# Optimization experiments

Measured on AMD Instinct MI355X. Metric: run time of the kernel, lower is better.

## Reference

```python
import jax, jax.numpy as jnp
from jax import lax
import numpy as np

D_MODEL = 1024
BATCH = 8
SEQ = 2048
DEPTH = 1

MEM_LEN = 256
HEAD_DIM = 64
NSA_HEADS = 16
NSA_KV_GROUPS = 4
NSA_HPG = NSA_HEADS // NSA_KV_GROUPS
CMP_LEN = 32
CMP_STRIDE = 16
CMP_HIDDEN = 256
SEL_BLOCK = 64
SEL_TOPK = 8
WINDOW = 512
Q_BLOCK = 128
ROPE_THETA = 500000.0
ROPE_DIM = HEAD_DIM // 4
RNN_WIDTH = D_MODEL
RNN_BLOCKS = 16
RNN_BLOCK_DIM = RNN_WIDTH // RNN_BLOCKS
CONV_WIDTH = 4
RGLRU_C = 8.0
XATTN_HEADS = 4
XATTN_WIDTH = XATTN_HEADS * HEAD_DIM
D_FF = 4 * D_MODEL
N_BRANCHES = 3
RMS_EPS = 1e-6

NSA_Q = NSA_HEADS * HEAD_DIM
NSA_KV = NSA_KV_GROUPS * HEAD_DIM
NSA_GATES = NSA_HEADS * 3
IN_WIDTHS = (NSA_Q, NSA_KV, NSA_KV, NSA_KV, NSA_KV, NSA_KV, NSA_KV, NSA_GATES,
             RNN_WIDTH, RNN_WIDTH, XATTN_WIDTH, N_BRANCHES * D_MODEL)
D_IN = sum(IN_WIDTHS)


def rms_norm(x, g):
    xf = x.astype(jnp.float32)
    y = xf * lax.rsqrt(jnp.mean(xf * xf, axis=-1, keepdims=True) + RMS_EPS)
    return (y * g.astype(jnp.float32)).astype(x.dtype)


def masked_softmax(s, mask):
    s = jnp.where(mask, s.astype(jnp.float32), -jnp.inf)
    m = jnp.max(s, axis=-1, keepdims=True)
    m = jnp.where(jnp.isfinite(m), m, 0.0)
    e = jnp.exp(s - m)
    return e / jnp.maximum(jnp.sum(e, axis=-1, keepdims=True), 1e-30)


def rope_tables(pos):
    inv = 1.0 / (ROPE_THETA ** (jnp.arange(0, ROPE_DIM, 2, dtype=jnp.float32) / ROPE_DIM))
    ang = pos.astype(jnp.float32)[:, None] * inv[None, :]
    return jnp.cos(ang), jnp.sin(ang)


def apply_partial_rope(x, cos, sin):
    half = ROPE_DIM // 2
    xf = x.astype(jnp.float32)
    x1 = xf[..., :half]
    x2 = xf[..., half:ROPE_DIM]
    out = jnp.concatenate([x1 * cos - x2 * sin, x2 * cos + x1 * sin, xf[..., ROPE_DIM:]], axis=-1)
    return out.astype(x.dtype)


def cmp_to_sel_weights(n_cmp, n_sel):
    c0 = np.arange(n_cmp)[:, None] * CMP_STRIDE
    s0 = np.arange(n_sel)[None, :] * SEL_BLOCK
    ov = np.clip(np.minimum(c0 + CMP_LEN, s0 + SEL_BLOCK) - np.maximum(c0, s0), 0, None)
    return (ov / CMP_LEN).astype(np.float32)


def compress_blocks(kv, pos_emb, w1, w2):
    B, G, S, hd = kv.shape
    n_cmp = (S - CMP_LEN) // CMP_STRIDE + 1
    idx = jnp.arange(n_cmp)[:, None] * CMP_STRIDE + jnp.arange(CMP_LEN)[None, :]
    blocks = kv[:, :, idx, :] + pos_emb
    flat = blocks.reshape(B, G, n_cmp, CMP_LEN * hd)
    return jax.nn.gelu(flat @ w1) @ w2


def nsa_mixer(q, k_c, v_c, k_s, v_s, k_w, v_w, gates):
    B, G, Hg, S, hd = q.shape
    n_cmp = k_c.shape[2]
    n_sel = S // SEL_BLOCK
    n_top = min(SEL_TOPK, n_sel)
    nq = S // Q_BLOCK
    scale = HEAD_DIM ** -0.5
    c2s = jnp.asarray(cmp_to_sel_weights(n_cmp, n_sel))
    cmp_end = jnp.arange(n_cmp) * CMP_STRIDE + (CMP_LEN - 1)
    ks_blocks = k_s.reshape(B, G, n_sel, SEL_BLOCK, hd)
    vs_blocks = v_s.reshape(B, G, n_sel, SEL_BLOCK, hd)
    kw_pad = jnp.pad(k_w, ((0, 0), (0, 0), (WINDOW, 0), (0, 0)))
    vw_pad = jnp.pad(v_w, ((0, 0), (0, 0), (WINDOW, 0), (0, 0)))
    bi = jnp.arange(B)[:, None, None, None]
    gi = jnp.arange(G)[None, :, None, None]
    blk_ids = jnp.arange(n_sel)

    def block(args):
        i, q_b, g_b = args
        t = i * Q_BLOCK + jnp.arange(Q_BLOCK)
        s_c = jnp.einsum('bghqd,bgnd->bghqn', q_b, k_c) * scale
        p_c = masked_softmax(s_c, cmp_end[None, :] <= t[:, None])
        o_c = jnp.einsum('bghqn,bgnd->bghqd', p_c.astype(q_b.dtype), v_c)
        imp = jnp.einsum('bghqn,ns->bgqs', p_c, c2s)
        cur = (t // SEL_BLOCK)[:, None]
        forced = (blk_ids == 0) | (blk_ids == cur) | (blk_ids == cur - 1)
        future = blk_ids * SEL_BLOCK > t[:, None]
        imp = jnp.where(forced, jnp.inf, jnp.where(future, -jnp.inf, imp))
        _, idx = lax.top_k(imp, n_top)
        k_g = ks_blocks[bi, gi, idx]
        v_g = vs_blocks[bi, gi, idx]
        key_pos = (idx[..., None] * SEL_BLOCK + jnp.arange(SEL_BLOCK)).reshape(B, G, 1, Q_BLOCK, n_top * SEL_BLOCK)
        s_s = jnp.einsum('bghqd,bgqkld->bghqkl', q_b, k_g).reshape(B, G, Hg, Q_BLOCK, n_top * SEL_BLOCK) * scale
        p_s = masked_softmax(s_s, key_pos <= t[:, None])
        o_s = jnp.einsum('bghqkl,bgqkld->bghqd',
                         p_s.astype(q_b.dtype).reshape(B, G, Hg, Q_BLOCK, n_top, SEL_BLOCK), v_g)
        start = i * Q_BLOCK
        k_b = lax.dynamic_slice_in_dim(kw_pad, start, Q_BLOCK + WINDOW, axis=2)
        v_b = lax.dynamic_slice_in_dim(vw_pad, start, Q_BLOCK + WINDOW, axis=2)
        w_pos = start - WINDOW + jnp.arange(Q_BLOCK + WINDOW)
        mask_w = (w_pos[None, :] <= t[:, None]) & (w_pos[None, :] > t[:, None] - WINDOW)
        s_w = jnp.einsum('bghqd,bgkd->bghqk', q_b, k_b) * scale
        p_w = masked_softmax(s_w, mask_w)
        o_w = jnp.einsum('bghqk,bgkd->bghqd', p_w.astype(q_b.dtype), v_b)
        return g_b[..., 0:1] * o_c + g_b[..., 1:2] * o_s + g_b[..., 2:3] * o_w

    q_blocks = jnp.moveaxis(q.reshape(B, G, Hg, nq, Q_BLOCK, hd), 3, 0)
    g_blocks = jnp.moveaxis(gates.reshape(B, G, Hg, nq, Q_BLOCK, 3), 3, 0)
    out = lax.map(block, (jnp.arange(nq), q_blocks, g_blocks))
    out = jnp.moveaxis(out, 0, 3).reshape(B, G, Hg, S, hd)
    return out.transpose(0, 3, 1, 2, 4).reshape(B, S, G * Hg * hd)


def causal_depthwise_conv(x, w, b):
    S = x.shape[1]
    xp = jnp.pad(x, ((0, 0), (CONV_WIDTH - 1, 0), (0, 0)))
    y = b
    for k in range(CONV_WIDTH):
        y = y + xp[:, k:k + S, :] * w[k]
    return y


def rg_lru(xr, w_a, b_a, w_i, b_i, lam):
    B, S, C = xr.shape
    xb = xr.reshape(B, S, RNN_BLOCKS, RNN_BLOCK_DIM)
    r = jax.nn.sigmoid(jnp.einsum('bsnk,nkj->bsnj', xb, w_a).reshape(B, S, C) + b_a)
    gi = jax.nn.sigmoid(jnp.einsum('bsnk,nkj->bsnj', xb, w_i).reshape(B, S, C) + b_i)
    log_a = -RGLRU_C * r.astype(jnp.float32) * jax.nn.softplus(-lam.astype(jnp.float32))
    a = jnp.exp(log_a)
    mult = jnp.sqrt(-jnp.expm1(2.0 * log_a))
    u = mult * (gi * xr).astype(jnp.float32)

    def combine(c1, c2):
        a1, b1 = c1
        a2, b2 = c2
        return a1 * a2, a2 * b1 + b2

    _, h = lax.associative_scan(combine, (a, u), axis=1)
    return h.astype(xr.dtype)


def cross_attention(q_x, mem, g_mem, w_mem_kv, w_xo):
    B, S, _ = q_x.shape
    M = mem.shape[1]
    q = q_x.reshape(B, S, XATTN_HEADS, HEAD_DIM)
    kv = (rms_norm(mem, g_mem) @ w_mem_kv).reshape(B, M, 2, XATTN_HEADS, HEAD_DIM)
    s = jnp.einsum('bshd,bmhd->bhsm', q, kv[:, :, 0]) * (HEAD_DIM ** -0.5)
    p = jax.nn.softmax(s.astype(jnp.float32), axis=-1).astype(q.dtype)
    o = jnp.einsum('bhsm,bmhd->bshd', p, kv[:, :, 1]).reshape(B, S, XATTN_WIDTH)
    return o @ w_xo


def setup_inputs(seed: int = 0) -> dict:
    key = jax.random.key(seed)
    ks = jax.random.split(key, 32)
    L = DEPTH

    def nrm(k, shape, fan_in):
        return jax.random.normal(k, shape, jnp.float32) * (fan_in ** -0.5)

    def gain(k, shape):
        return 1.0 + 0.02 * jax.random.normal(k, shape, jnp.float32)

    def small(k, shape):
        return 0.02 * jax.random.normal(k, shape, jnp.float32)

    u = jax.random.uniform(ks[20], (L, RNN_WIDTH), jnp.float32, 0.9, 0.999) ** (1.0 / RGLRU_C)
    rg_lambda = jnp.log(u) - jnp.log1p(-u)
    return {
        "x": jax.random.normal(ks[0], (BATCH, SEQ, D_MODEL), jnp.float32),
        "mem": jax.random.normal(ks[1], (BATCH, MEM_LEN, D_MODEL), jnp.float32),
        "g_mix": gain(ks[2], (L, D_MODEL)),
        "w_in": nrm(ks[3], (L, D_MODEL, D_IN), D_MODEL),
        "cmp_pos_k": small(ks[4], (L, CMP_LEN, HEAD_DIM)),
        "cmp_pos_v": small(ks[5], (L, CMP_LEN, HEAD_DIM)),
        "w_cmp_k1": nrm(ks[6], (L, CMP_LEN * HEAD_DIM, CMP_HIDDEN), CMP_LEN * HEAD_DIM),
        "w_cmp_k2": nrm(ks[7], (L, CMP_HIDDEN, HEAD_DIM), CMP_HIDDEN),
        "w_cmp_v1": nrm(ks[8], (L, CMP_LEN * HEAD_DIM, CMP_HIDDEN), CMP_LEN * HEAD_DIM),
        "w_cmp_v2": nrm(ks[9], (L, CMP_HIDDEN, HEAD_DIM), CMP_HIDDEN),
        "conv_w": nrm(ks[10], (L, CONV_WIDTH, RNN_WIDTH), CONV_WIDTH),
        "conv_b": small(ks[11], (L, RNN_WIDTH)),
        "w_rg_a": nrm(ks[12], (L, RNN_BLOCKS, RNN_BLOCK_DIM, RNN_BLOCK_DIM), RNN_BLOCK_DIM),
        "b_rg_a": small(ks[13], (L, RNN_WIDTH)),
        "w_rg_i": nrm(ks[14], (L, RNN_BLOCKS, RNN_BLOCK_DIM, RNN_BLOCK_DIM), RNN_BLOCK_DIM),
        "b_rg_i": small(ks[15], (L, RNN_WIDTH)),
        "rg_lambda": rg_lambda,
        "g_mem": gain(ks[16], (L, D_MODEL)),
        "w_mem_kv": nrm(ks[17], (L, D_MODEL, 2 * XATTN_WIDTH), D_MODEL),
        "w_xo": nrm(ks[18], (L, XATTN_WIDTH, D_MODEL), XATTN_WIDTH),
        "w_o": nrm(ks[19], (L, D_MODEL, D_MODEL), D_MODEL),
        "g_mlp": gain(ks[21], (L, D_MODEL)),
        "w_up": nrm(ks[22], (L, D_MODEL, D_FF), D_MODEL),
        "w_down": nrm(ks[23], (L, D_FF, D_MODEL), D_FF),
        "g_final": gain(ks[24], (D_MODEL,)),
    }


def reference(x, mem, g_mix, w_in, cmp_pos_k, cmp_pos_v, w_cmp_k1, w_cmp_k2, w_cmp_v1, w_cmp_v2,
              conv_w, conv_b, w_rg_a, b_rg_a, w_rg_i, b_rg_i, rg_lambda, g_mem, w_mem_kv, w_xo,
              w_o, g_mlp, w_up, w_down, g_final):
    B, S, D = x.shape
    G, Hg, hd = NSA_KV_GROUPS, NSA_HPG, HEAD_DIM
    offsets = np.cumsum(IN_WIDTHS)[:-1].tolist()
    cos, sin = rope_tables(jnp.arange(S))
    n_cmp = (S - CMP_LEN) // CMP_STRIDE + 1
    cos_c, sin_c = rope_tables(jnp.arange(n_cmp) * CMP_STRIDE + (CMP_LEN - 1))

    def to_groups(t):
        return t.reshape(B, S, G, hd).transpose(0, 2, 1, 3)

    h = x
    for l in range(DEPTH):
        u = rms_norm(h, g_mix[l])
        z = u @ w_in[l]
        (q_n, kc_raw, vc_raw, k_s, v_s, k_w, v_w, nsa_g,
         x_rnn, g_rnn, q_x, merge_g) = jnp.split(z, offsets, axis=-1)

        q = q_n.reshape(B, S, G, Hg, hd).transpose(0, 2, 3, 1, 4)
        q = apply_partial_rope(q, cos, sin)
        k_s = apply_partial_rope(to_groups(k_s), cos, sin)
        k_w = apply_partial_rope(to_groups(k_w), cos, sin)
        k_c = compress_blocks(to_groups(kc_raw), cmp_pos_k[l], w_cmp_k1[l], w_cmp_k2[l])
        k_c = apply_partial_rope(k_c, cos_c, sin_c)
        v_c = compress_blocks(to_groups(vc_raw), cmp_pos_v[l], w_cmp_v1[l], w_cmp_v2[l])
# ... rest of the reference not shown
```

## Files before the change

### kernel.hip

```cpp
#include <hip/hip_runtime.h>
#include <hip/hip_cooperative_groups.h>
#include <cstdint>
#include <cstdio>
namespace cg = cooperative_groups;

#ifndef MULTI
#define MULTI 0
#endif

typedef unsigned short bf16_t;
typedef short bf16x8 __attribute__((ext_vector_type(8)));
typedef float f32x4 __attribute__((ext_vector_type(4)));
typedef __bf16 bfv2 __attribute__((ext_vector_type(2)));
typedef float f32x2 __attribute__((ext_vector_type(2)));
typedef unsigned u32x4 __attribute__((ext_vector_type(4)));
typedef unsigned u32x2 __attribute__((ext_vector_type(2)));
#define DEV __device__ __forceinline__
DEV int opaque_tid() { int t = threadIdx.x & 255; asm volatile("" : "+v"(t)); return t; }
DEV int opaque_tid512() { int t = threadIdx.x; asm volatile("" : "+v"(t)); return t; }
#define MFMA16(a, b, c) __builtin_amdgcn_mfma_f32_16x16x32_bf16((a), (b), (c), 0, 0, 0)

constexpr int T = 16384, S = 2048;
constexpr int ZW = 4480;
constexpr int C_Q = 0, C_KC = 1024, C_VC = 1280, C_KS = 1536, C_KW = 1792, C_XR = 2048, C_GR = 3072, C_QX = 4096, C_G = 4352;
// ... 8 lines not shown
constexpr size_t O_WTXO = O_WTO + (size_t)1024 * 1024 * 2;
constexpr size_t O_WTMKV = O_WTXO + (size_t)1024 * 256 * 2;
constexpr size_t O_WTCK1 = O_WTMKV + (size_t)512 * 1024 * 2;
constexpr size_t O_WTCV1 = O_WTCK1 + (size_t)256 * 2048 * 2;
constexpr size_t O_WAT = O_WTCV1 + (size_t)256 * 2048 * 2;
constexpr size_t O_WIT = O_WAT + (size_t)16 * 64 * 64 * 2;
constexpr size_t O_ROPEC = O_WIT + (size_t)16 * 64 * 64 * 2;
constexpr size_t O_ROPES = O_ROPEC + (size_t)2048 * 8 * 4;
constexpr size_t O_MEMN = O_ROPES + (size_t)2048 * 8 * 4;
constexpr size_t O_MEMK = O_MEMN + (size_t)2048 * 1024 * 2;
constexpr size_t O_MEMVT = O_MEMK + (size_t)2048 * 256 * 2;
constexpr size_t O_HIDK = O_MEMVT + (size_t)2048 * 256 * 2;
constexpr size_t O_HIDV = O_HIDK + (size_t)4096 * 256 * 2;
constexpr size_t O_KC = O_HIDV + (size_t)4096 * 256 * 2;
constexpr size_t O_VCT = O_KC + (size_t)32 * 128 * 64 * 2;
constexpr size_t O_AUX_END = O_VCT + (size_t)32 * 64 * 128 * 2;
static_assert(O_AUX_END <= (size_t)64 << 20, "aux overflow");
constexpr size_t MiB = (size_t)1 << 20;
constexpr size_t W_U = 0, W_ZA = 32 * MiB, W_VST = 172 * MiB, W_VWT = 180 * MiB, W_YX = 188 * MiB, W_Y = 220 * MiB;
constexpr size_t W_H = 32 * MiB, W_VN = 0, W_HID = 96 * MiB;

struct Params {
    const float *x, *mem, *g_mix, *w_in, *cpk, *cpv, *wk1, *wk2, *wv1, *wv2, *conv_w, *conv_b, *w_a, *b_a, *w_i, *b_i, *lam,
        *g_mem, *w_mkv, *w_xo, *w_o, *g_mlp, *w_up, *w_down, *g_final;
    float* out;
    char* ws;
};

DEV float bf2f(bf16_t h) { return __uint_as_float(((unsigned)h) << 16); }
DEV unsigned pk2(float lo, float hi) { f32x2 v = {lo, hi}; bfv2 b = __builtin_convertvector(v, bfv2); return __builtin_bit_cast(unsigned, b); }
DEV bf16_t f2bf(float f) { return (bf16_t)(pk2(f, 0.f) & 0xffffu); }
// ... 76 lines not shown
    const int e = job * 256 + (threadIdx.x & 255);
    const int pos = e >> 3, i = e & 7;
    const double inv = exp(-(double)i * 0.125 * 13.122363377404328);
    const double ang = (double)pos * inv;
    const double kq = rint(ang * 0.6366197723675814);
    const double r = ang - kq * 1.5707963267948966;
    const double r2 = r * r;
    const double sn = r * (1.0 + r2 * (-1.0 / 6 + r2 * (1.0 / 120 + r2 * (-1.0 / 5040 + r2 * (1.0 / 362880 + r2 * (-1.0 / 39916800 + r2 * (1.0 / 6227020800.0)))))));
    const double cs = 1.0 + r2 * (-0.5 + r2 * (1.0 / 24 + r2 * (-1.0 / 720 + r2 * (1.0 / 40320 + r2 * (-1.0 / 3628800 + r2 * (1.0 / 479001600.0))))));
    const int q = ((int)kq) & 3;
    double s_, c_;
    if (q == 0) { s_ = sn; c_ = cs; } else if (q == 1) { s_ = cs; c_ = -sn; } else if (q == 2) { s_ = -sn; c_ = -cs; } else { s_ = -cs; c_ = sn; }
    ct[e] = (float)c_; st[e] = (float)s_;
}

struct ALPlain {
    const bf16_t* A; int lda; int ks;
    const char* base; unsigned off0;
    DEV void init(int row0, int lrow, int lk) { base = (const char*)(A + (size_t)row0 * lda); off0 = (unsigned)(lrow * lda + lk) * 2u; }
    DEV u32x4 load(int i, int k0) const { return *(const u32x4*)(base + (off0 + (unsigned)(i * 128 * lda) + (unsigned)(k0 >> 6) * (unsigned)(ks * 2))); }
    DEV u32x4 fix(int, const u32x4& v, int) const { return v; }
};
struct ALCmp {
    const bf16_t* ZA; const float* spos; int colbase;
    unsigned roff[4]; int lk_;
    DEV void init(int row0, int lrow, int lk) {
        lk_ = lk;
#pragma unroll
        for (int i = 0; i < 4; ++i) {
            const int row = row0 + lrow + 64 * i;
// ... 80 lines not shown
DEV uint2 pk4(const f32x4& a) { return make_uint2(pk2(a[0], a[1]), pk2(a[2], a[3])); }

namespace pg8 {
#define PG8_LAS __attribute__((address_space(3)))
typedef unsigned short bf16_t;
typedef short bf16x8 __attribute__((ext_vector_type(8)));
typedef float f32x4 __attribute__((ext_vector_type(4)));
typedef unsigned u32x4 __attribute__((ext_vector_type(4)));
constexpr int BM = 256, BK = 64, HALF = 128, HTB = HALF * BK * 2  , STAGE_BYTES = 8 * HTB, NXCD = 8, WGM = 8;

__host__ __device__ __forceinline__ int lds_byte(int r, int c) { const int st = (r >> 4) * 2 + (c >> 5), rr = r & 15, cc = c & 31, ob = rr * 64 + cc * 2; return st * 1024 + (ob ^ (((ob >> 9) & 1) << 5)); }
__host__ __device__ __forceinline__ void stage_rc(int b, int& R, int& C) { const int st = b / 1024, sb = b % 1024, swz = sb ^ (((sb >> 9) & 1) << 5); R = (st >> 1) * 16 + swz / 64; C = (st & 1) * 32 + (swz % 64) / 2; }
__host__ __device__ __forceinline__ int perm32(int rho) { const int n = rho >> 4, i = rho & 15; return 8 * (i >> 2) + 4 * n + (i & 3); }

struct Unit { int pm, pn; };
struct Gemm { const bf16_t* A; const bf16_t* Bt; int M, N, K, lda, ldb; };

struct StaticOrder {
    int nM, nN, nwg, G, c;
    __host__ __device__ void init(int M, int N, int G_, int c_) { nM = M / BM; nN = N / BM; nwg = nM * nN; G = G_; c = c_; }
    __host__ __device__ bool next(int i, Unit& u) const {
        const long L = (long)i * G + c; if (L >= nwg) return false;
        int wgid = (int)L; { const int q = nwg / NXCD, r = nwg % NXCD, xcd = wgid % NXCD, off = wgid / NXCD; wgid = (xcd < r ? xcd * (q + 1) : r * (q + 1) + (xcd - r) * q) + off; }
        const int nig = WGM * nN, gid = wgid / nig, fm = gid * WGM, gsz = (nM - fm) < WGM ? (nM - fm) : WGM;
        u.pm = fm + ((wgid % nig) % gsz); u.pn = (wgid % nig) / gsz; return true;
    }
    __device__ __forceinline__ void a_ready(const Unit&) const {}
    __device__ __forceinline__ void done(const Unit&) const {}
};

template <class Epi, class Sched, bool ALIGN_EPI = false, bool SP2 = false>
__device__ __forceinline__ void gemm_phase(PG8_LAS unsigned char* lds, const Gemm g, const Sched& S, const Epi& E) {
    const int tid = opaque_tid512(), wid = __builtin_amdgcn_readfirstlane(tid >> 6), lane = tid & 63, wr = wid >> 2, wc = wid & 3, fr = lane & 15, fq = lane >> 4;
    const int K = g.K, nt = K / BK;
    unsigned voffA[2], voffB[2];
#pragma unroll
    for (int i = 0; i < 2; ++i) { int R, C; stage_rc(tid * 16 + i * 8192, R, C); const int Rb = Epi::PERM ? ((R & ~31) + perm32(R & 31)) : R;
        voffA[i] = (unsigned)(R * g.lda + C) * 2u; voffB[i] = (unsigned)(Rb * g.ldb + C) * 2u; }
    const size_t kstep = (size_t)(BK * 2);
    const size_t hstepA = (size_t)HALF * g.lda * 2, hstepB = (size_t)HALF * g.ldb * 2;
    const size_t tstepA = 2 * hstepA, tstepB = 2 * hstepB;
    const unsigned ldsw = (unsigned)wid * 1024u;
    const int aoff = lds_byte(wr * 64 + fr, fq * 8), boff = lds_byte(wc * 32 + fr, fq * 8);
#define PG8_SA(b, h) (((b) * 2 + (h)) * HTB)
#define PG8_SB(b, h) ((4 + (b) * 2 + (h)) * HTB)
#define PG8_STAGE(bufoff, gbase, voff) do { _Pragma("unroll") for (int _i = 0; _i < 2; ++_i) \
        __builtin_amdgcn_global_load_lds((const unsigned*)((const char*)(gbase) + (voff)[_i]), (PG8_LAS unsigned*)(lds + (bufoff) + ldsw + _i * 8192), 16, 0, 0); } while (0)
#define PG8_LDA(dst, b, h) do { _Pragma("unroll") for (int m = 0; m < 4; ++m) _Pragma("unroll") for (int k = 0; k < 2; ++k) dst[m][k] = *(const PG8_LAS bf16x8*)(lds + PG8_SA(b, h) + aoff + m * 2048 + k * 1024); } while (0)
#define PG8_LDB(dst, b, h) do { _Pragma("unroll") for (int n = 0; n < 2; ++n) _Pragma("unroll") for (int k = 0; k < 2; ++k) dst[n][k] = *(const PG8_LAS bf16x8*)(lds + PG8_SB(b, h) + boff + n * 2048 + k * 1024); } while (0)
#define PG8_MMA(ai, bj, At, Bt) do { __builtin_amdgcn_s_setprio(1); _Pragma("unroll") for (int m = 0; m < 4; ++m) _Pragma("unroll") for (int n = 0; n < 2; ++n) _Pragma("unroll") for (int k = 0; k < 2; ++k) \
        acc[ai][bj][m][n] = __builtin_amdgcn_mfma_f32_16x16x32_bf16(Bt[n][k], At[m][k], acc[ai][bj][m][n], 0, 0, 0); __builtin_amdgcn_s_setprio(0); } while (0)
#define PG8_WAIT_V(n) asm volatile("s_waitcnt vmcnt(" #n ")" ::: "memory")
#define PG8_WAIT_L(n) asm volatile("s_waitcnt lgkmcnt(" #n ")" ::: "memory")
#define PG8_BAR __builtin_amdgcn_s_barrier()
#define PG8_SCHED __builtin_amdgcn_sched_barrier(0)
    Unit cur, nxt; int ui = 0;
    if (!S.next(0, cur)) return;
    f32x4 acc[2][2][4][2];
#pragma unroll
    for (int a = 0; a < 2; ++a)
#pragma unroll
        for (int b = 0; b < 2; ++b)
#pragma unroll
            for (int m = 0; m < 4; ++m)
#pragma unroll
                for (int n = 0; n < 2; ++n) acc[a][b][m][n] = (f32x4){0.f, 0.f, 0.f, 0.f};
    bf16x8 At[4][2], B0[2][2], B1[2][2];
    const char* cA = (const char*)g.A + (size_t)cur.pm * tstepA; const char* cB = (const char*)g.Bt + (size_t)cur.pn * tstepB;
    S.a_ready(cur);
    if constexpr (SP2) {
        PG8_STAGE(PG8_SB(0, 0), cB, voffB); PG8_STAGE(PG8_SB(0, 1), cB + hstepB, voffB); PG8_STAGE(PG8_SA(0, 0), cA, voffA); PG8_STAGE(PG8_SA(0, 1), cA + hstepA, voffA);
        if (wr == 1) PG8_BAR;
        PG8_WAIT_V(2); PG8_BAR;
        PG8_STAGE(PG8_SB(1, 0), cB + kstep, voffB); PG8_STAGE(PG8_SA(1, 0), cA + kstep, voffA); PG8_STAGE(PG8_SB(1, 1), cB + hstepB + kstep, voffB);
        PG8_WAIT_V(6); PG8_BAR;
    } else {
        PG8_STAGE(PG8_SB(0, 0), cB, voffB); PG8_STAGE(PG8_SA(0, 0), cA, voffA); PG8_STAGE(PG8_SB(0, 1), cB + hstepB, voffB); PG8_STAGE(PG8_SA(0, 1), cA + hstepA, voffA);
        if (wr == 1) PG8_BAR;
        PG8_WAIT_V(4); PG8_BAR;
        PG8_STAGE(PG8_SB(1, 0), cB + kstep, voffB); PG8_STAGE(PG8_SA(1, 0), cA + kstep, voffA); PG8_STAGE(PG8_SB(1, 1), cB + hstepB + kstep, voffB);
        PG8_WAIT_V(6); PG8_BAR;
    }
    for (;;) {
        const bool has_next = S.next(ui + 1, nxt);
        const char* nA = has_next ? (const char*)g.A + (size_t)nxt.pm * tstepA : cA; const char* nB = has_next ? (const char*)g.Bt + (size_t)nxt.pn * tstepB : cB;
        for (int t = 0; t < nt; t += 2) {
            const bool last = (t == nt - 2);
            const char* a1 = cA + (size_t)(t + 1) * kstep;
            const char* a2 = last ? nA : cA + (size_t)(t + 2) * kstep; const char* b2 = last ? nB : cB + (size_t)(t + 2) * kstep;
            const char* a3 = a2 + kstep; const char* b3 = b2 + kstep;
            if (last && has_next) S.a_ready(nxt);
            if constexpr (SP2) {
            PG8_LDB(B0, 0, 0); PG8_LDB(B1, 0, 1); PG8_SCHED; PG8_LDA(At, 0, 0); PG8_STAGE(PG8_SA(1, 1), a1 + hstepA, voffA);
            PG8_WAIT_V(8); PG8_WAIT_L(0); PG8_BAR; PG8_MMA(0, 0, At, B0); PG8_MMA(0, 1, At, B1); PG8_BAR; PG8_SCHED;
            PG8_LDA(At, 0, 1); PG8_STAGE(PG8_SB(0, 0), b2, voffB); PG8_STAGE(PG8_SB(0, 1), b2 + hstepB, voffB); PG8_STAGE(PG8_SA(0, 0), a2, voffA);
            PG8_WAIT_V(8); PG8_WAIT_L(0); PG8_BAR; PG8_MMA(1, 0, At, B0); PG8_MMA(1, 1, At, B1); PG8_BAR; PG8_SCHED;
            PG8_LDB(B0, 1, 0); PG8_LDB(B1, 1, 1); PG8_SCHED; PG8_LDA(At, 1, 0); PG8_STAGE(PG8_SA(0, 1), a2 + hstepA, voffA);
            PG8_WAIT_V(8); PG8_WAIT_L(0); PG8_BAR; PG8_MMA(0, 0, At, B0); PG8_MMA(0, 1, At, B1); PG8_BAR; PG8_SCHED;
            PG8_LDA(At, 1, 1); PG8_STAGE(PG8_SB(1, 0), b3, voffB); PG8_STAGE(PG8_SB(1, 1), b3 + hstepB, voffB); PG8_STAGE(PG8_SA(1, 0), a3, voffA);
            PG8_WAIT_V(8); PG8_WAIT_L(0); PG8_BAR; PG8_MMA(1, 0, At, B0); PG8_MMA(1, 1, At, B1); PG8_BAR; PG8_SCHED;
            } else {
            PG8_LDB(B0, 0, 0); PG8_SCHED; PG8_LDA(At, 0, 0); PG8_STAGE(PG8_SA(1, 1), a1 + hstepA, voffA);
            PG8_WAIT_L(8); PG8_BAR; PG8_WAIT_L(0); PG8_MMA(0, 0, At, B0); PG8_BAR; PG8_SCHED;
            PG8_LDB(B1, 0, 1); PG8_STAGE(PG8_SB(0, 0), b2, voffB);
            PG8_BAR; PG8_WAIT_L(0); PG8_MMA(0, 1, At, B1); PG8_BAR;
            PG8_LDA(At, 0, 1); PG8_STAGE(PG8_SA(0, 0), a2, voffA);
            PG8_BAR; PG8_WAIT_L(0); PG8_MMA(1, 0, At, B0); PG8_BAR; PG8_SCHED;
            PG8_STAGE(PG8_SB(0, 1), b2 + hstepB, voffB);
            PG8_WAIT_V(6); PG8_BAR; PG8_MMA(1, 1, At, B1); PG8_BAR;
            PG8_LDB(B0, 1, 0); PG8_SCHED; PG8_LDA(At, 1, 0); PG8_STAGE(PG8_SA(0, 1), a2 + hstepA, voffA);
            PG8_WAIT_L(8); PG8_BAR; PG8_WAIT_L(0); PG8_MMA(0, 0, At, B0); PG8_BAR; PG8_SCHED;
            PG8_LDB(B1, 1, 1); PG8_STAGE(PG8_SB(1, 0), b3, voffB);
            PG8_BAR; PG8_WAIT_L(0); PG8_MMA(0, 1, At, B1); PG8_BAR;
            PG8_LDA(At, 1, 1); PG8_STAGE(PG8_SA(1, 0), a3, voffA);
            PG8_BAR; PG8_WAIT_L(0); PG8_MMA(1, 0, At, B0); PG8_BAR; PG8_SCHED;
            PG8_STAGE(PG8_SB(1, 1), b3 + hstepB, voffB);
            PG8_WAIT_V(6); PG8_BAR; PG8_MMA(1, 1, At, B1); PG8_BAR;
            }
        }
        if constexpr (ALIGN_EPI) { if (wr == 0) PG8_BAR; }
        if constexpr (!Epi::AFTER_DRAIN) { E(acc, cur, wr, wc, fr, fq); S.done(cur); }
        if (!has_next) break;
#pragma unroll
        for (int a = 0; a < 2; ++a)
#pragma unroll
            for (int b = 0; b < 2; ++b)
#pragma unroll
                for (int m = 0; m < 4; ++m)
#pragma unroll
// ... 56 lines not shown
                    const float c4[4] = {cs.x, cs.y, cs.z, cs.w}, s4[4] = {sn.x, sn.y, sn.z, sn.w};
#pragma unroll
                    for (int j = 0; j < 4; ++j) {
                        const float pr = __shfl_xor(a[j], 32);
                        a[j] = (fq & 2) ? (a[j] * c4[j] + pr * s4[j]) : (a[j] * c4[j] - pr * s4[j]);
                    }
                }
                int zc0 = col0;
                if (col0 >= 4864) {
                    zc0 = col0 - 512;
#pragma unroll
                    for (int j = 0; j < 4; ++j) a[j] = sigm(a[j]);
                }
                if (zc0 < ZW) *(uint2*)(ZA + (size_t)row * ZW + zc0 + 4 * fq) = pk4(a);
            }
        }
    }
};
struct PEpiMemKV {
    PG8_EPI_HEAD
    bf16_t *MK, *MVT;
    DEV void operator()(const f32x4 (&acc)[2][2][4][2], const pg8::Unit& u, int wr, int wc, int fr, int fq) const {
        asm volatile("" : "+v"(fr), "+v"(fq));
        PG8_FOR_TILES {
            const int r = u.pm * 256 + ai * 128 + wr * 64 + m * 16 + fr, c = u.pn * 256 + bj * 128 + wc * 32 + n * 16 + 4 * fq;
            const int b = r >> 8, mm = r & 255;
            const f32x4 a = acc[ai][bj][m][n];
            if (u.pn == 0) { const int h = (c >> 6) & 3, d = c & 63; *(uint2*)(MK + ((size_t)(b * 4 + h) * 256 + mm) * 64 + d) = pk4(a); }
            else {
#pragma unroll
// ... 435 lines not shown
#pragma unroll
    for (int dt = 0; dt < 4; ++dt) { tot[dt][0] = (f32x4){0.f, 0.f, 0.f, 0.f}; tot[dt][1] = (f32x4){0.f, 0.f, 0.f, 0.f}; }
    const float one[2] = {1.f, 1.f};
    attn_fold(tot, st, one);
#pragma unroll
    for (int qt = 0; qt < 2; ++qt)
#pragma unroll
        for (int dt = 0; dt < 4; ++dt)
            *(uint2*)((dry ? (bf16_t*)(P.ws + W_Y) + (size_t)(b * S + t0 + 16 * qt + fr) * 1024 : ZA + (size_t)(b * S + t0 + 16 * qt + fr) * ZW + C_QX) + h * 64 + 16 * dt + 4 * fq) =
                make_uint2(pk2(tot[dt][qt][0], tot[dt][qt][1]), pk2(tot[dt][qt][2], tot[dt][qt][3]));
}

DEV void nsa_job(const Params& P, int job, char* smem, bool dry) {
    char* aux = (char*)P.out;
    bf16_t* ZA = (bf16_t*)(P.ws + W_ZA);
    const int bg = job & 31, qb = 63 - (job >> 5), b = bg >> 2, g = bg & 3, t0 = qb * 32;
    bf16_t* sK = (bf16_t*)smem;
    bf16_t* sVt = (bf16_t*)(smem + 20480);
    float* sImp = (float*)(smem + 38912);
    unsigned* sSel = (unsigned*)(smem + 38912 + 4096);
    constexpr int KVBUF = 9728;
    const int tid = opaque_tid(), w = tid >> 6, lane = tid & 63, fr = lane & 15, fq = lane >> 4;
    const int head = g * 4 + (fr & 3);
    const int qi0 = 8 * w + (fr >> 2);
    int tq[2];
    bf16x8 qf[2][2];
#pragma unroll
    for (int qt = 0; qt < 2; ++qt) {
        tq[qt] = t0 + qi0 + 4 * qt;
        const bf16_t* rowp = ZA + (size_t)(b * S + tq[qt]) * ZW;
#pragma unroll
// ... 240 lines not shown
            asm volatile("s_waitcnt vmcnt(0)" ::: "memory");
        } else {
            XB_SPIN(xb_ld(&bar[XB_XGEN(b.x)]) == gen, bar);
            __builtin_amdgcn_fence(__ATOMIC_ACQUIRE, "agent");
            asm volatile("s_waitcnt vmcnt(0)" ::: "memory");
        }
    }
    __syncthreads();
}
constexpr size_t W_BAR = 252 * MiB;

constexpr int HALF_SMEM = 56320;
constexpr int SMEM_BYTES = 131072;

extern __shared__ __attribute__((aligned(16))) char dyn_smem[];
#define RUN_PG8(EPI_T, EPI_OBJ, A_, LDA_, BT_, LDB_, M_, N_, K_) { pg8::Gemm g_; g_.A = (A_); g_.Bt = (BT_); g_.M = (M_); g_.N = (N_); g_.K = (K_); g_.lda = (LDA_); g_.ldb = (LDB_); \
        pg8::StaticOrder so_; so_.init((M_), (N_), (int)gridDim.x, (int)blockIdx.x); __syncthreads(); \
        pg8::gemm_phase<EPI_T, pg8::StaticOrder, true, true>((PG8_LAS unsigned char*)dyn_smem, g_, so_, (EPI_OBJ)); __syncthreads(); }

template <int PH, bool DRY = false>
DEV void run_phase(const Params& P, char* smem) {
    const int nb = gridDim.x, bid = blockIdx.x, sub = opaque_tid512() >> 8;
    char* hsm = smem + sub * HALF_SMEM;
    char* aux = (char*)P.out;
    char* ws = P.ws;
    bf16_t* ZA = (bf16_t*)(ws + W_ZA);
    if (PH == 0) {
        for (int pj = bid; pj < (5088 + 4096 + 512 + 64) / 2; pj += nb) {
            int j = 2 * pj + sub;
            if (j < 5088) {
                bool done = false;
#define TR(SRC, LD, DSTOFF, KK, NN, MAP, BLK)                                                                                  \
    if (!done) { const int nrt = (NN) / 64, nt = nrt * ((KK) / 64);                                                              \
        if (j < nt) { transpose_tile((SRC), (LD), (bf16_t*)(aux + (DSTOFF)), (KK), (j % nrt) * 64, (j / nrt) * 64, (MAP), hsm, (BLK) ? (NN) : 0); done = true; } else j -= nt; }
                TR(P.w_in, 7984, O_WTA, 1024, 5120, 1, 0)
                TR(P.w_in, 7984, O_WTB, 1024, 4096, 2, 0)
                TR(P.w_up, 4096, O_WTUP, 1024, 4096, 0, 0)
                TR(P.w_down, 1024, O_WTDN, 4096, 1024, 0, 0)
                TR(P.w_o, 1024, O_WTO, 1024, 1024, 0, 0)
                TR(P.w_xo, 1024, O_WTXO, 256, 1024, 0, 0)
                TR(P.w_mkv, 512, O_WTMKV, 1024, 512, 0, 0)
                TR(P.wk1, 256, O_WTCK1, 2048, 256, 0, 0)
                TR(P.wv1, 256, O_WTCV1, 2048, 256, 0, 0)
#undef TR
                if (!done) {
                    if (j < 16) transpose_tile(P.w_a + j * 4096, 64, (bf16_t*)(aux + O_WAT) + j * 4096, 64, 0, 0, 0, hsm);
                    else { j -= 16; transpose_tile(P.w_i + j * 4096, 64, (bf16_t*)(aux + O_WIT) + j * 4096, 64, 0, 0, 0, hsm); }
                }
                continue;
            }
            j -= 5088;
            if (j < 4096) { rownorm<false>(P.x, P.g_mix, (bf16_t*)(ws + W_U), nullptr, j * 4 + (opaque_tid() >> 6)); continue; }
            j -= 4096;
            if (j < 512) { rownorm<false>(P.mem, P.g_mem, (bf16_t*)(aux + O_MEMN), nullptr, j * 4 + (opaque_tid() >> 6)); continue; }
            j -= 512;
            rope_job((float*)(aux + O_ROPEC), (float*)(aux + O_ROPES), j);
        }
    } else if (PH == 1) {
        { PEpiMemKV ep; ep.MK = (bf16_t*)(aux + O_MEMK); ep.MVT = (bf16_t*)(aux + O_MEMVT);
          RUN_PG8(PEpiMemKV, ep, (const bf16_t*)(aux + O_MEMN), 1024, (const bf16_t*)(aux + O_WTMKV), 1024, 2048, 512, 1024) }
        { PEpiZA ep; ep.ZA = ZA; ep.VST = (bf16_t*)(ws + W_VST); ep.VWT = (bf16_t*)(ws + W_VWT); ep.ropec = (const float*)(aux + O_ROPEC); ep.ropes = (const float*)(aux + O_ROPES);
          RUN_PG8(PEpiZA, ep, (const bf16_t*)(ws + W_U), 1024, (const bf16_t*)(aux + O_WTA), 1024, 16384, 5120, 1024) }
    } else if (PH == 2) {
        for (int job = bid; job < 32 + 256 + 256; job += nb) {
            if (job < 32) {
                const int which = job >> 4, pm = job & 15;
                float* sPos = (float*)(smem + 73728);
                __syncthreads();
                if (threadIdx.x < 256) { const float* pg = which ? P.cpv : P.cpk; const int t8 = threadIdx.x * 8; *(float4*)(sPos + t8) = *(const float4*)(pg + t8); *(float4*)(sPos + t8 + 4) = *(const float4*)(pg + t8 + 4); }
                ALCmp al; al.ZA = ZA; al.spos = sPos; al.colbase = which ? C_VC : C_KC;
                EpiHid ep{(bf16_t*)(aux + (which ? O_HIDV : O_HIDK))};
                gemm_tile<8, 4, true>(al, (const bf16_t*)(aux + (which ? O_WTCV1 : O_WTCK1)), 2048, 64, 2048, pm, 0, ep, smem);
            } else if (job < 288) rnn_job(P, 2 * (job - 32) + sub, hsm, DRY);
            else xattn_job(P, 2 * (job - 288) + sub, hsm, DRY);
        }
    } else if (PH == 3) {
        for (int pj = bid; pj < 1016; pj += nb) cmp2_job(P, 2 * pj + sub);
    } else if (PH == 4) {
        for (int job = bid; job < 1024; job += nb) nsa_job(P, 2 * job + sub, hsm, DRY);
        if (!DRY) { PEpiBf<0> ep; ep.O = (bf16_t*)(ws + W_YX); ep.ldo = 1024;
          RUN_PG8(PEpiBf<0>, ep, ZA + C_QX, ZW, (const bf16_t*)(aux + O_WTXO), 256, 16384, 1024, 256) }
    } else if (PH == 5) {
        { PEpiMerge ep; ep.ZA = ZA; ep.YX = (const bf16_t*)(ws + W_YX); ep.Y = (bf16_t*)(ws + W_Y);
          RUN_PG8(PEpiMerge, ep, (const bf16_t*)(ws + W_U), 1024, (const bf16_t*)(aux + O_WTB), 1024, 16384, 4096, 1024) }
    } else if (PH == 6) {
        { PEpiRes ep; ep.R = P.x; ep.O = (float*)(ws + W_H);
          RUN_PG8(PEpiRes, ep, (const bf16_t*)(ws + W_Y), 1024, (const bf16_t*)(aux + O_WTO), 1024, 16384, 1024, 1024) }
    } else if (PH == 7) {
        for (int pj = bid; pj < 2048; pj += nb) rownorm<false>((const float*)(ws + W_H), P.g_mlp, (bf16_t*)(ws + W_VN), nullptr, (2 * pj + sub) * 4 + (opaque_tid() >> 6));
// ... 54 lines not shown
```

Measured before the change: 1.233 ms.

## Run compression MLP first layer through pipelined 256-tile GEMM with row gather

Replaces the old 32-job gemm_tile compression hidden-layer GEMM, which folded positional embeddings into the A operand, with the pipelined pg8 GEMM path. A gather mode computes per-row A offsets straight into the ZA buffer. The positional contribution (pos @ W1) is precomputed as a per-column bias in phase 0 and added in a new epilogue before GeLU. The change also reorders NSA job indexing to interleave query blocks. The aim is to use the faster MFMA pipeline and better load balance for this phase, at the cost of an extra precompute pass, clamped rows doing redundant loads, and the rnn/xattn jobs now running after the GEMM instead of alongside it.

```diff
diff --git a/kernel.hip b/kernel.hip
--- a/kernel.hip
+++ b/kernel.hip
@@ -46,7 +46,8 @@
 constexpr size_t O_HIDV = O_HIDK + (size_t)4096 * 256 * 2;
 constexpr size_t O_KC = O_HIDV + (size_t)4096 * 256 * 2;
 constexpr size_t O_VCT = O_KC + (size_t)32 * 128 * 64 * 2;
-constexpr size_t O_AUX_END = O_VCT + (size_t)32 * 64 * 128 * 2;
+constexpr size_t O_PB = O_VCT + (size_t)32 * 64 * 128 * 2;
+constexpr size_t O_AUX_END = O_PB + 16384;
 static_assert(O_AUX_END <= (size_t)64 << 20, "aux overflow");
 constexpr size_t MiB = (size_t)1 << 20;
 constexpr size_t W_U = 0, W_ZA = 32 * MiB, W_VST = 172 * MiB, W_VWT = 180 * MiB, W_YX = 188 * MiB, W_Y = 220 * MiB;
@@ -153,6 +154,23 @@
     ct[e] = (float)c_; st[e] = (float)s_;
 }
 
+DEV void posbias_job(const Params& P, float* PB, int job, char* smem) {
+    float* sred = (float*)smem;
+    const int tid = opaque_tid(), which = job >> 5, cgi = (job >> 3) & 3, kc = job & 7, c = cgi * 64 + (tid & 63), kp = tid >> 6;
+    const float* pos = (which ? P.cpv : P.cpk) + kc * 256 + kp * 64;
+    const float* w1 = (which ? P.wv1 : P.wk1) + (size_t)(kc * 256 + kp * 64) * 256 + c;
+    float a0 = 0.f, a1 = 0.f, a2 = 0.f, a3 = 0.f;
+#pragma unroll 4
+    for (int k = 0; k < 64; k += 4) {
+        a0 += pos[k] * w1[(size_t)k * 256]; a1 += pos[k + 1] * w1[(size_t)(k + 1) * 256];
+        a2 += pos[k + 2] * w1[(size_t)(k + 2) * 256]; a3 += pos[k + 3] * w1[(size_t)(k + 3) * 256];
+    }
+    __syncthreads();
+    sred[kp * 64 + (tid & 63)] = (a0 + a1) + (a2 + a3);
+    __syncthreads();
+    if (tid < 64) PB[(which * 8 + kc) * 256 + c] = (sred[tid] + sred[64 + tid]) + (sred[128 + tid] + sred[192 + tid]);
+}
+
 struct ALPlain {
     const bf16_t* A; int lda; int ks;
     const char* base; unsigned off0;
@@ -263,7 +281,7 @@
 __host__ __device__ __forceinline__ int perm32(int rho) { const int n = rho >> 4, i = rho & 15; return 8 * (i >> 2) + 4 * n + (i & 3); }
 
 struct Unit { int pm, pn; };
-struct Gemm { const bf16_t* A; const bf16_t* Bt; int M, N, K, lda, ldb; };
+struct Gemm { const bf16_t* A; const bf16_t* Bt; int M, N, K, lda, ldb; int gather; };
 
 struct StaticOrder {
     int nM, nN, nwg, G, c;
@@ -282,12 +300,12 @@
 __device__ __forceinline__ void gemm_phase(PG8_LAS unsigned char* lds, const Gemm g, const Sched& S, const Epi& E) {
     const int tid = opaque_tid512(), wid = __builtin_amdgcn_readfirstlane(tid >> 6), lane = tid & 63, wr = wid >> 2, wc = wid & 3, fr = lane & 15, fq = lane >> 4;
     const int K = g.K, nt = K / BK;
-    unsigned voffA[2], voffB[2];
+    unsigned voffA2[2][2], voffB[2];
 #pragma unroll
     for (int i = 0; i < 2; ++i) { int R, C; stage_rc(tid * 16 + i * 8192, R, C); const int Rb = Epi::PERM ? ((R & ~31) + perm32(R & 31)) : R;
-        voffA[i] = (unsigned)(R * g.lda + C) * 2u; voffB[i] = (unsigned)(Rb * g.ldb + C) * 2u; }
-    const size_t kstep = (size_t)(BK * 2);
-    const size_t hstepA = (size_t)HALF * g.lda * 2, hstepB = (size_t)HALF * g.ldb * 2;
+        voffA2[0][i] = (unsigned)(R * g.lda + C) * 2u; voffA2[1][i] = voffA2[0][i]; voffB[i] = (unsigned)(Rb * g.ldb + C) * 2u; }
+    const size_t kstepB = (size_t)(BK * 2), kstepA = g.gather ? (size_t)(ZW * 2) : kstepB;
+    const size_t hstepA = g.gather ? (size_t)0 : (size_t)HALF * g.lda * 2, hstepB = (size_t)HALF * g.ldb * 2;
     const size_t tstepA = 2 * hstepA, tstepB = 2 * hstepB;
     const unsigned ldsw = (unsigned)wid * 1024u;
     const int aoff = lds_byte(wr * 64 + fr, fq * 8), boff = lds_byte(wc * 32 + fr, fq * 8);
@@ -315,19 +333,28 @@
 #pragma unroll
                 for (int n = 0; n < 2; ++n) acc[a][b][m][n] = (f32x4){0.f, 0.f, 0.f, 0.f};
     bf16x8 At[4][2], B0[2][2], B1[2][2];
-    const char* cA = (const char*)g.A + (size_t)cur.pm * tstepA; const char* cB = (const char*)g.Bt + (size_t)cur.pn * tstepB;
+    const char* cA = (const char*)g.A + (g.gather ? (size_t)0 : (size_t)cur.pm * tstepA); const char* cB = (const char*)g.Bt + (size_t)cur.pn * tstepB;
+    if (g.gather) {
+#pragma unroll
+        for (int h = 0; h < 2; ++h)
+#pragma unroll
+            for (int i = 0; i < 2; ++i) { int R, C; stage_rc(tid * 16 + i * 8192, R, C);
+                int r = cur.pm * 256 + h * HALF + R; r = r < NCROWS ? r : NCROWS - 1;
+                const int bg = r / NCMP, n = r - bg * NCMP;
+                voffA2[h][i] = (unsigned)((((bg >> 2) * ::S + 16 * n) * ZW + (cur.pn ? C_VC : C_KC) + (bg & 3) * 64 + C) * 2); }
+    }
     S.a_ready(cur);
     if constexpr (SP2) {
-        PG8_STAGE(PG8_SB(0, 0), cB, voffB); PG8_STAGE(PG8_SB(0, 1), cB + hstepB, voffB); PG8_STAGE(PG8_SA(0, 0), cA, voffA); PG8_STAGE(PG8_SA(0, 1), cA + hstepA, voffA);
+        PG8_STAGE(PG8_SB(0, 0), cB, voffB); PG8_STAGE(PG8_SB(0, 1), cB + hstepB, voffB); PG8_STAGE(PG8_SA(0, 0), cA, voffA2[0]); PG8_STAGE(PG8_SA(0, 1), cA + hstepA, voffA2[1]);
         if (wr == 1) PG8_BAR;
         PG8_WAIT_V(2); PG8_BAR;
-        PG8_STAGE(PG8_SB(1, 0), cB + kstep, voffB); PG8_STAGE(PG8_SA(1, 0), cA + kstep, voffA); PG8_STAGE(PG8_SB(1, 1), cB + hstepB + kstep, voffB);
+        PG8_STAGE(PG8_SB(1, 0), cB + kstepB, voffB); PG8_STAGE(PG8_SA(1, 0), cA + kstepA, voffA2[0]); PG8_STAGE(PG8_SB(1, 1), cB + hstepB + kstepB, voffB);
         PG8_WAIT_V(6); PG8_BAR;
     } else {
-        PG8_STAGE(PG8_SB(0, 0), cB, voffB); PG8_STAGE(PG8_SA(0, 0), cA, voffA); PG8_STAGE(PG8_SB(0, 1), cB + hstepB, voffB); PG8_STAGE(PG8_SA(0, 1), cA + hstepA, voffA);
+        PG8_STAGE(PG8_SB(0, 0), cB, voffB); PG8_STAGE(PG8_SA(0, 0), cA, voffA2[0]); PG8_STAGE(PG8_SB(0, 1), cB + hstepB, voffB); PG8_STAGE(PG8_SA(0, 1), cA + hstepA, voffA2[1]);
         if (wr == 1) PG8_BAR;
         PG8_WAIT_V(4); PG8_BAR;
-        PG8_STAGE(PG8_SB(1, 0), cB + kstep, voffB); PG8_STAGE(PG8_SA(1, 0), cA + kstep, voffA); PG8_STAGE(PG8_SB(1, 1), cB + hstepB + kstep, voffB);
+        PG8_STAGE(PG8_SB(1, 0), cB + kstepB, voffB); PG8_STAGE(PG8_SA(1, 0), cA + kstepA, voffA2[0]); PG8_STAGE(PG8_SB(1, 1), cB + hstepB + kstepB, voffB);
         PG8_WAIT_V(6); PG8_BAR;
     }
     for (;;) {
@@ -335,33 +362,33 @@
         const char* nA = has_next ? (const char*)g.A + (size_t)nxt.pm * tstepA : cA; const char* nB = has_next ? (const char*)g.Bt + (size_t)nxt.pn * tstepB : cB;
         for (int t = 0; t < nt; t += 2) {
             const bool last = (t == nt - 2);
-            const char* a1 = cA + (size_t)(t + 1) * kstep;
-            const char* a2 = last ? nA : cA + (size_t)(t + 2) * kstep; const char* b2 = last ? nB : cB + (size_t)(t + 2) * kstep;
-            const char* a3 = a2 + kstep; const char* b3 = b2 + kstep;
+            const char* a1 = cA + (size_t)(t + 1) * kstepA;
+            const char* a2 = last ? nA : cA + (size_t)(t + 2) * kstepA; const char* b2 = last ? nB : cB + (size_t)(t + 2) * kstepB;
+            const char* a3 = a2 + kstepA; const char* b3 = b2 + kstepB;
             if (last && has_next) S.a_ready(nxt);
             if constexpr (SP2) {
-            PG8_LDB(B0, 0, 0); PG8_LDB(B1, 0, 1); PG8_SCHED; PG8_LDA(At, 0, 0); PG8_STAGE(PG8_SA(1, 1), a1 + hstepA, voffA);
+            PG8_LDB(B0, 0, 0); PG8_LDB(B1, 0, 1); PG8_SCHED; PG8_LDA(At, 0, 0); PG8_STAGE(PG8_SA(1, 1), a1 + hstepA, voffA2[1]);
             PG8_WAIT_V(8); PG8_WAIT_L(0); PG8_BAR; PG8_MMA(0, 0, At, B0); PG8_MMA(0, 1, At, B1); PG8_BAR; PG8_SCHED;
-            PG8_LDA(At, 0, 1); PG8_STAGE(PG8_SB(0, 0), b2, voffB); PG8_STAGE(PG8_SB(0, 1), b2 + hstepB, voffB); PG8_STAGE(PG8_SA(0, 0), a2, voffA);
+            PG8_LDA(At, 0, 1); PG8_STAGE(PG8_SB(0, 0), b2, voffB); PG8_STAGE(PG8_SB(0, 1), b2 + hstepB, voffB); PG8_STAGE(PG8_SA(0, 0), a2, voffA2[0]);
             PG8_WAIT_V(8); PG8_WAIT_L(0); PG8_BAR; PG8_MMA(1, 0, At, B0); PG8_MMA(1, 1, At, B1); PG8_BAR; PG8_SCHED;
-            PG8_LDB(B0, 1, 0); PG8_LDB(B1, 1, 1); PG8_SCHED; PG8_LDA(At, 1, 0); PG8_STAGE(PG8_SA(0, 1), a2 + hstepA, voffA);
+            PG8_LDB(B0, 1, 0); PG8_LDB(B1, 1, 1); PG8_SCHED; PG8_LDA(At, 1, 0); PG8_STAGE(PG8_SA(0, 1), a2 + hstepA, voffA2[1]);
             PG8_WAIT_V(8); PG8_WAIT_L(0); PG8_BAR; PG8_MMA(0, 0, At, B0); PG8_MMA(0, 1, At, B1); PG8_BAR; PG8_SCHED;
-            PG8_LDA(At, 1, 1); PG8_STAGE(PG8_SB(1, 0), b3, voffB); PG8_STAGE(PG8_SB(1, 1), b3 + hstepB, voffB); PG8_STAGE(PG8_SA(1, 0), a3, voffA);
+            PG8_LDA(At, 1, 1); PG8_STAGE(PG8_SB(1, 0), b3, voffB); PG8_STAGE(PG8_SB(1, 1), b3 + hstepB, voffB); PG8_STAGE(PG8_SA(1, 0), a3, voffA2[0]);
             PG8_WAIT_V(8); PG8_WAIT_L(0); PG8_BAR; PG8_MMA(1, 0, At, B0); PG8_MMA(1, 1, At, B1); PG8_BAR; PG8_SCHED;
             } else {
-            PG8_LDB(B0, 0, 0); PG8_SCHED; PG8_LDA(At, 0, 0); PG8_STAGE(PG8_SA(1, 1), a1 + hstepA, voffA);
+            PG8_LDB(B0, 0, 0); PG8_SCHED; PG8_LDA(At, 0, 0); PG8_STAGE(PG8_SA(1, 1), a1 + hstepA, voffA2[1]);
             PG8_WAIT_L(8); PG8_BAR; PG8_WAIT_L(0); PG8_MMA(0, 0, At, B0); PG8_BAR; PG8_SCHED;
             PG8_LDB(B1, 0, 1); PG8_STAGE(PG8_SB(0, 0), b2, voffB);
             PG8_BAR; PG8_WAIT_L(0); PG8_MMA(0, 1, At, B1); PG8_BAR;
-            PG8_LDA(At, 0, 1); PG8_STAGE(PG8_SA(0, 0), a2, voffA);
+            PG8_LDA(At, 0, 1); PG8_STAGE(PG8_SA(0, 0), a2, voffA2[0]);
             PG8_BAR; PG8_WAIT_L(0); PG8_MMA(1, 0, At, B0); PG8_BAR; PG8_SCHED;
             PG8_STAGE(PG8_SB(0, 1), b2 + hstepB, voffB);
             PG8_WAIT_V(6); PG8_BAR; PG8_MMA(1, 1, At, B1); PG8_BAR;
-            PG8_LDB(B0, 1, 0); PG8_SCHED; PG8_LDA(At, 1, 0); PG8_STAGE(PG8_SA(0, 1), a2 + hstepA, voffA);
+            PG8_LDB(B0, 1, 0); PG8_SCHED; PG8_LDA(At, 1, 0); PG8_STAGE(PG8_SA(0, 1), a2 + hstepA, voffA2[1]);
             PG8_WAIT_L(8); PG8_BAR; PG8_WAIT_L(0); PG8_MMA(0, 0, At, B0); PG8_BAR; PG8_SCHED;
             PG8_LDB(B1, 1, 1); PG8_STAGE(PG8_SB(1, 0), b3, voffB);
             PG8_BAR; PG8_WAIT_L(0); PG8_MMA(0, 1, At, B1); PG8_BAR;
-            PG8_LDA(At, 1, 1); PG8_STAGE(PG8_SA(1, 0), a3, voffA);
+            PG8_LDA(At, 1, 1); PG8_STAGE(PG8_SA(1, 0), a3, voffA2[0]);
             PG8_BAR; PG8_WAIT_L(0); PG8_MMA(1, 0, At, B0); PG8_BAR; PG8_SCHED;
             PG8_STAGE(PG8_SB(1, 1), b3 + hstepB, voffB);
             PG8_WAIT_V(6); PG8_BAR; PG8_MMA(1, 1, At, B1); PG8_BAR;
@@ -448,6 +475,23 @@
                 }
                 if (zc0 < ZW) *(uint2*)(ZA + (size_t)row * ZW + zc0 + 4 * fq) = pk4(a);
             }
+        }
+    }
+};
+struct PEpiHid {
+    PG8_EPI_HEAD
+    bf16_t *HK, *HV; const float* pb;
+    DEV void operator()(const f32x4 (&acc)[2][2][4][2], const pg8::Unit& u, int wr, int wc, int fr, int fq) const {
+        asm volatile("" : "+v"(fr), "+v"(fq));
+        bf16_t* H = u.pn ? HV : HK;
+        PG8_FOR_TILES {
+            const int r = u.pm * 256 + ai * 128 + wr * 64 + m * 16 + fr, c = bj * 128 + wc * 32 + n * 16 + 4 * fq;
+            float4 bb = *(const float4*)(pb + (u.pn * 8) * 256 + c);
+#pragma unroll
+            for (int kc = 1; kc < 8; ++kc) { const float4 t4 = *(const float4*)(pb + (u.pn * 8 + kc) * 256 + c); bb.x += t4.x; bb.y += t4.y; bb.z += t4.z; bb.w += t4.w; }
+            f32x4 a = acc[ai][bj][m][n];
+            a[0] = gelu_t(a[0] + bb.x); a[1] = gelu_t(a[1] + bb.y); a[2] = gelu_t(a[2] + bb.z); a[3] = gelu_t(a[3] + bb.w);
+            if (r < NCROWS) *(uint2*)(H + (size_t)r * 256 + c) = pk4(a);
         }
     }
 };
@@ -913,7 +957,7 @@
 DEV void nsa_job(const Params& P, int job, char* smem, bool dry) {
     char* aux = (char*)P.out;
     bf16_t* ZA = (bf16_t*)(P.ws + W_ZA);
-    const int bg = job & 31, qb = 63 - (job >> 5), b = bg >> 2, g = bg & 3, t0 = qb * 32;
+    const int pj_ = job >> 1, bg = pj_ & 31, qb = 63 - (2 * (pj_ >> 5) + (job & 1)), b = bg >> 2, g = bg & 3, t0 = qb * 32;
     bf16_t* sK = (bf16_t*)smem;
     bf16_t* sVt = (bf16_t*)(smem + 20480);
     float* sImp = (float*)(smem + 38912);
@@ -1184,7 +1228,7 @@
 constexpr int SMEM_BYTES = 131072;
 
 extern __shared__ __attribute__((aligned(16))) char dyn_smem[];
-#define RUN_PG8(EPI_T, EPI_OBJ, A_, LDA_, BT_, LDB_, M_, N_, K_) { pg8::Gemm g_; g_.A = (A_); g_.Bt = (BT_); g_.M = (M_); g_.N = (N_); g_.K = (K_); g_.lda = (LDA_); g_.ldb = (LDB_); \
+#define RUN_PG8(EPI_T, EPI_OBJ, A_, LDA_, BT_, LDB_, M_, N_, K_) { pg8::Gemm g_; g_.A = (A_); g_.Bt = (BT_); g_.M = (M_); g_.N = (N_); g_.K = (K_); g_.lda = (LDA_); g_.ldb = (LDB_); g_.gather = 0; \
         pg8::StaticOrder so_; so_.init((M_), (N_), (int)gridDim.x, (int)blockIdx.x); __syncthreads(); \
         pg8::gemm_phase<EPI_T, pg8::StaticOrder, true, true>((PG8_LAS unsigned char*)dyn_smem, g_, so_, (EPI_OBJ)); __syncthreads(); }
 
@@ -1196,7 +1240,7 @@
     char* ws = P.ws;
     bf16_t* ZA = (bf16_t*)(ws + W_ZA);
     if (PH == 0) {
-        for (int pj = bid; pj < (5088 + 4096 + 512 + 64) / 2; pj += nb) {
+        for (int pj = bid; pj < (5088 + 4096 + 512 + 64 + 64) / 2; pj += nb) {
             int j = 2 * pj + sub;
             if (j < 5088) {
                 bool done = false;
@@ -1224,7 +1268,9 @@
             j -= 4096;
             if (j < 512) { rownorm<false>(P.mem, P.g_mem, (bf16_t*)(aux + O_MEMN), nullptr, j * 4 + (opaque_tid() >> 6)); continue; }
             j -= 512;
-            rope_job((float*)(aux + O_ROPEC), (float*)(aux + O_ROPES), j);
+            if (j < 64) { rope_job((float*)(aux + O_ROPEC), (float*)(aux + O_ROPES), j); continue; }
+            j -= 64;
+            posbias_job(P, (float*)(aux + O_PB), j, hsm);
         }
     } else if (PH == 1) {
         { PEpiMemKV ep; ep.MK = (bf16_t*)(aux + O_MEMK); ep.MVT = (bf16_t*)(aux + O_MEMVT);
@@ -1232,17 +1278,13 @@
         { PEpiZA ep; ep.ZA = ZA; ep.VST = (bf16_t*)(ws + W_VST); ep.VWT = (bf16_t*)(ws + W_VWT); ep.ropec = (const float*)(aux + O_ROPEC); ep.ropes = (const float*)(aux + O_ROPES);
           RUN_PG8(PEpiZA, ep, (const bf16_t*)(ws + W_U), 1024, (const bf16_t*)(aux + O_WTA), 1024, 16384, 5120, 1024) }
     } else if (PH == 2) {
-        for (int job = bid; job < 32 + 256 + 256; job += nb) {
-            if (job < 32) {
-                const int which = job >> 4, pm = job & 15;
-                float* sPos = (float*)(smem + 73728);
-                __syncthreads();
-                if (threadIdx.x < 256) { const float* pg = which ? P.cpv : P.cpk; const int t8 = threadIdx.x * 8; *(float4*)(sPos + t8) = *(const float4*)(pg + t8); *(float4*)(sPos + t8 + 4) = *(const float4*)(pg + t8 + 4); }
-                ALCmp al; al.ZA = ZA; al.spos = sPos; al.colbase = which ? C_VC : C_KC;
-                EpiHid ep{(bf16_t*)(aux + (which ? O_HIDV : O_HIDK))};
-                gemm_tile<8, 4, true>(al, (const bf16_t*)(aux + (which ? O_WTCV1 : O_WTCK1)), 2048, 64, 2048, pm, 0, ep, smem);
-            } else if (job < 288) rnn_job(P, 2 * (job - 32) + sub, hsm, DRY);
-            else xattn_job(P, 2 * (job - 288) + sub, hsm, DRY);
+        { PEpiHid ep; ep.HK = (bf16_t*)(aux + O_HIDK); ep.HV = (bf16_t*)(aux + O_HIDV); ep.pb = (const float*)(aux + O_PB);
+          pg8::Gemm g_; g_.A = ZA; g_.Bt = (const bf16_t*)(aux + O_WTCK1); g_.M = 4096; g_.N = 512; g_.K = 2048; g_.lda = ZW; g_.ldb = 2048; g_.gather = 1;
+          pg8::StaticOrder so_; so_.init(4096, 512, (int)gridDim.x, (int)blockIdx.x); __syncthreads();
+          pg8::gemm_phase<PEpiHid, pg8::StaticOrder, true, true>((PG8_LAS unsigned char*)dyn_smem, g_, so_, ep); __syncthreads(); }
+        for (int job = bid; job < 512; job += nb) {
+            if (job < 256) rnn_job(P, 2 * job + sub, hsm, DRY);
+            else xattn_job(P, 2 * (job - 256) + sub, hsm, DRY);
         }
     } else if (PH == 3) {
         for (int pj = bid; pj < 1016; pj += nb) cmp2_job(P, 2 * pj + sub);
```

Measured after the change: 1.217 ms. About the same (-1.3%).
